# Kernel optimization log

Hardware: AMD Instinct MI355X
Metric: run time of the kernel (lower is better)

Reference implementation:

```python
"""Hybrid bidirectional encoder trunk (DEPTH layers) applied to two request groups with shared weights.

Per layer:
  h = RMSNorm(x)
  one combined input projection h @ w_in -> [NA q,k,v | retention q,k,v,g | branch gate logits A,R]
  branch A: 2-D neighbourhood attention on the 64-wide token grid (8x16 clamped window, learned 2-D relative bias)
  branch R: bidirectional multi-scale retention (chunkwise recurrent, one scan per direction, per-head GroupNorm, swish gate)
  each branch projected to D_MODEL, merged by per-channel sigmoid gates from h, then one output projection; residual add
  h = RMSNorm(x); gated MLP with centred depthwise conv (width 3) between up-projection and activation; residual add
Final RMSNorm.

Inputs : x_prompt (BATCH, SEQ, D_MODEL), x_sample (DEC_BATCH, DEC_SEQ, D_MODEL), weights stacked over DEPTH.
Outputs: (y_prompt (BATCH, SEQ, D_MODEL), y_sample (DEC_BATCH, DEC_SEQ, D_MODEL)).
"""
import jax, jax.numpy as jnp
from jax import lax
import numpy as np

D_MODEL = 1024
BATCH = 16
SEQ = 4096
DEPTH = 4
DEC_BATCH = 1
DEC_SEQ = 16384

GRID_W = 64
NA_HEADS = 8
NA_HEAD_DIM = 64
NA_WIDTH = NA_HEADS * NA_HEAD_DIM
NA_WH = 8
NA_WW = 16
RET_HEADS = 4
RET_QK_DIM = 128
RET_V_DIM = 256
RET_QK_WIDTH = RET_HEADS * RET_QK_DIM
RET_V_WIDTH = RET_HEADS * RET_V_DIM
RET_CHUNK = 128
ROPE_BASE = 10000.0
D_FF = 2816
CONV_WIDTH = 3
EPS = 1e-6
SPLIT_SIZES = (NA_WIDTH, NA_WIDTH, NA_WIDTH,
               RET_QK_WIDTH, RET_QK_WIDTH, RET_V_WIDTH, RET_V_WIDTH,
               D_MODEL, D_MODEL)
D_IN = sum(SPLIT_SIZES)


def rms_norm(x, g):
    xf = x.astype(jnp.float32)
    y = xf * lax.rsqrt(jnp.mean(xf * xf, axis=-1, keepdims=True) + EPS)
    return (y * g.astype(jnp.float32)).astype(x.dtype)


def rope_tables(seq_len):
    inv_freq = ROPE_BASE ** (-jnp.arange(0, RET_QK_DIM, 2, dtype=jnp.float32) / RET_QK_DIM)
    ang = jnp.arange(seq_len, dtype=jnp.float32)[:, None] * inv_freq[None, :]
    return jnp.cos(ang)[:, None, :], jnp.sin(ang)[:, None, :]


def apply_rope(x, cos, sin):
    x1, x2 = jnp.split(x, 2, axis=-1)
    return jnp.concatenate([x1 * cos - x2 * sin, x1 * sin + x2 * cos], axis=-1)


def neighborhood_attention(q, k, v, rel_bias):
    """q,k,v: (B, S, H, dh); rel_bias: (H, 2*NA_WH-1, 2*NA_WW-1). Returns (B, S, H*dh)."""
    B, S, H, dh = q.shape
    rows = S // GRID_W
    wh = min(NA_WH, rows)
    scale = dh ** -0.5
    q = q.reshape(B, rows, GRID_W, H, dh)
    k = k.reshape(B, rows, GRID_W, H, dh)
    v = v.reshape(B, rows, GRID_W, H, dh)
    col = np.arange(GRID_W)
    col_start = np.clip(col - NA_WW // 2, 0, GRID_W - NA_WW)
    col_idx = col_start[:, None] + np.arange(NA_WW)[None, :]
    col_bias_idx = (col_idx - col[:, None]) + (NA_WW - 1)

    def one_row(r):
        rs = jnp.clip(r - wh // 2, 0, rows - wh)
        q_r = lax.dynamic_index_in_dim(q, r, axis=1, keepdims=False)
        k_band = lax.dynamic_slice_in_dim(k, rs, wh, axis=1)
        v_band = lax.dynamic_slice_in_dim(v, rs, wh, axis=1)
        k_win = k_band[:, :, col_idx]
        v_win = v_band[:, :, col_idx]
        s = jnp.einsum('bqhd,bwqchd->bhqwc', q_r, k_win).astype(jnp.float32) * scale
        row_bias_idx = (rs + jnp.arange(wh) - r) + (NA_WH - 1)
        bias = rel_bias[:, row_bias_idx[:, None, None], col_bias_idx[None, :, :]]
        s = s + jnp.transpose(bias, (0, 2, 1, 3)).astype(jnp.float32)[None]
        p = jax.nn.softmax(s.reshape(B, H, GRID_W, wh * NA_WW), axis=-1)
        p = p.reshape(B, H, GRID_W, wh, NA_WW).astype(v.dtype)
        return jnp.einsum('bhqwc,bwqchd->bqhd', p, v_win)

    out = lax.map(one_row, jnp.arange(rows))
    return jnp.transpose(out, (1, 0, 2, 3, 4)).reshape(B, S, H * dh)


def retention_scan(q, k, v, log_gamma, inclusive):
    """Chunkwise recurrent retention, one direction.
    q,k: (B,H,S,dk), v: (B,H,S,dv) float32; log_gamma: (H,). Returns (B,H,S,dv)."""
    B, H, S, dk = q.shape
    dv = v.shape[-1]
    C = RET_CHUNK
    N = S // C
    qc = jnp.transpose(q.reshape(B, H, N, C, dk), (2, 0, 1, 3, 4))
    kc = jnp.transpose(k.reshape(B, H, N, C, dk), (2, 0, 1, 3, 4))
    vc = jnp.transpose(v.reshape(B, H, N, C, dv), (2, 0, 1, 3, 4))
    idx = jnp.arange(C, dtype=jnp.float32)
    diff = idx[:, None] - idx[None, :]
    mask = diff >= 0 if inclusive else diff > 0
    lg = log_gamma[:, None, None]
    d_intra = jnp.where(mask[None], jnp.exp(jnp.maximum(diff, 0.0)[None] * lg), 0.0)
    q_decay = jnp.exp((idx + 1.0)[None, :] * log_gamma[:, None])[None, :, :, None]
    k_decay = jnp.exp((C - 1.0 - idx)[None, :] * log_gamma[:, None])[None, :, :, None]
    chunk_decay = jnp.exp(C * log_gamma)[None, :, None, None]

    def step(state, inp):
        q_i, k_i, v_i = inp
        intra = jnp.einsum('bhid,bhjd->bhij', q_i, k_i) * d_intra[None]
        o = jnp.einsum('bhij,bhjv->bhiv', intra, v_i) + \
            jnp.einsum('bhid,bhdv->bhiv', q_i * q_decay, state)
        state = state * chunk_decay + jnp.einsum('bhjd,bhjv->bhdv', k_i * k_decay, v_i)
        return state, o

    state0 = jnp.zeros((B, H, dk, dv), jnp.float32)
    _, o = lax.scan(step, state0, (qc, kc, vc))
    return jnp.transpose(o, (1, 2, 0, 3, 4)).reshape(B, H, S, dv)


def bidirectional_retention(q, k, v, lg_fwd, lg_bwd):
    """q,k: (B,S,H,dk), v: (B,S,H,dv) float32 -> (B,H,S,dv).
    Decay matrix: gamma_f^(n-m) for m<=n, gamma_b^(m-n) for m>n."""
    q = jnp.transpose(q, (0, 2, 1, 3))
    k = jnp.transpose(k, (0, 2, 1, 3))
    v = jnp.transpose(v, (0, 2, 1, 3))
    fwd = retention_scan(q, k, v, lg_fwd, True)
    bwd = retention_scan(q[:, :, ::-1], k[:, :, ::-1], v[:, :, ::-1], lg_bwd, False)[:, :, ::-1]
    return fwd + bwd


def head_group_norm(o, g):
    mu = jnp.mean(o, axis=-1, keepdims=True)
    var = jnp.mean(jnp.square(o - mu), axis=-1, keepdims=True)
    y = (o - mu) * lax.rsqrt(var + EPS)
    B, H, S, dv = o.shape
    y = jnp.transpose(y, (0, 2, 1, 3)).reshape(B, S, H * dv)
    return y * g.astype(jnp.float32)


def centred_depthwise_conv(u, w):
    up = jnp.pad(u, ((0, 0), (1, 1), (0, 0)))
    return up[:, :-2] * w[0] + up[:, 1:-1] * w[1] + up[:, 2:] * w[2]


def trunk(x, norm_mix_g, w_in, na_rel_bias, ret_decay_fwd, ret_decay_bwd, ret_norm_g,
          w_branch_attn, w_branch_ret, w_out, norm_ffn_g, w_up, ffn_conv_w, w_down, norm_final_g):
    B, S, _ = x.shape
    cos, sin = rope_tables(S)
    split_at = np.cumsum(SPLIT_SIZES)[:-1].tolist()
    for l in range(DEPTH):
        h = rms_norm(x, norm_mix_g[l])
        proj = h @ w_in[l]
        na_q, na_k, na_v, r_q, r_k, r_v, r_g, gate_a, gate_r = jnp.split(proj, split_at, axis=-1)
        a = neighborhood_attention(na_q.reshape(B, S, NA_HEADS, NA_HEAD_DIM),
                                   na_k.reshape(B, S, NA_HEADS, NA_HEAD_DIM),
                                   na_v.reshape(B, S, NA_HEADS, NA_HEAD_DIM),
                                   na_rel_bias[l])
        rq = apply_rope(r_q.astype(jnp.float32).reshape(B, S, RET_HEADS, RET_QK_DIM), cos, sin)
        rk = apply_rope(r_k.astype(jnp.float32).reshape(B, S, RET_HEADS, RET_QK_DIM), cos, sin) * (RET_QK_DIM ** -0.5)
        rv = r_v.astype(jnp.float32).reshape(B, S, RET_HEADS, RET_V_DIM)
        ro = bidirectional_retention(rq, rk, rv,
                                     jax.nn.log_sigmoid(ret_decay_fwd[l].astype(jnp.float32)),
                                     jax.nn.log_sigmoid(ret_decay_bwd[l].astype(jnp.float32)))
        ro = (jax.nn.silu(r_g.astype(jnp.float32)) * head_group_norm(ro, ret_norm_g[l])).astype(x.dtype)
        y_a = a @ w_branch_attn[l]
        y_r = ro @ w_branch_ret[l]
        mixed = jax.nn.sigmoid(gate_a) * y_a + jax.nn.sigmoid(gate_r) * y_r
        x = x + mixed @ w_out[l]
        h = rms_norm(x, norm_ffn_g[l])
        u = centred_depthwise_conv(h @ w_up[l], ffn_conv_w[l])
        gate, val = jnp.split(u, 2, axis=-1)
        x = x + (jax.nn.gelu(gate) * val) @ w_down[l]
    return rms_norm(x, norm_final_g)


def setup_inputs(seed: int = 0) -> dict:
    key = jax.random.key(seed)
    ks = jax.random.split(key, 16)
    f32 = jnp.float32

    def nrm(k, shape, scale):
        return jax.random.normal(k, shape, f32) * scale

    base_decay = jnp.log(2.0 ** (5.0 + jnp.arange(RET_HEADS, dtype=f32)) - 1.0)
    return {
        "x_prompt": nrm(ks[0], (BATCH, SEQ, D_MODEL), 1.0),
        "x_sample": nrm(ks[1], (DEC_BATCH, DEC_SEQ, D_MODEL), 1.0),
        "norm_mix_g": 1.0 + nrm(ks[2], (DEPTH, D_MODEL), 0.02),
        "w_in": nrm(ks[3], (DEPTH, D_MODEL, D_IN), D_MODEL ** -0.5),
        "na_rel_bias": nrm(ks[4], (DEPTH, NA_HEADS, 2 * NA_WH - 1, 2 * NA_WW - 1), 0.1),
        "ret_decay_fwd": base_decay[None, :] + nrm(ks[5], (DEPTH, RET_HEADS), 0.1),
        "ret_decay_bwd": base_decay[None, :] + nrm(ks[6], (DEPTH, RET_HEADS), 0.1),
        "ret_norm_g": 1.0 + nrm(ks[7], (DEPTH, RET_V_WIDTH), 0.02),
        "w_branch_attn": nrm(ks[8], (DEPTH, NA_WIDTH, D_MODEL), NA_WIDTH ** -0.5),
        "w_branch_ret": nrm(ks[9], (DEPTH, RET_V_WIDTH, D_MODEL), RET_V_WIDTH ** -0.5),
        "w_out": nrm(ks[10], (DEPTH, D_MODEL, D_MODEL), D_MODEL ** -0.5),
        "norm_ffn_g": 1.0 + nrm(ks[11], (DEPTH, D_MODEL), 0.02),
        "w_up": nrm(ks[12], (DEPTH, D_MODEL, 2 * D_FF), D_MODEL ** -0.5),
        "ffn_conv_w": nrm(ks[13], (DEPTH, CONV_WIDTH, 2 * D_FF), CONV_WIDTH ** -0.5),
        "w_down": nrm(ks[14], (DEPTH, D_FF, D_MODEL), D_FF ** -0.5),
        "norm_final_g": 1.0 + nrm(ks[15], (D_MODEL,), 0.02),
    }


def reference(x_prompt, x_sample, norm_mix_g, w_in, na_rel_bias, ret_decay_fwd, ret_decay_bwd,
              ret_norm_g, w_branch_attn, w_branch_ret, w_out, norm_ffn_g, w_up, ffn_conv_w,
              w_down, norm_final_g):
    y_prompt = trunk(x_prompt, norm_mix_g, w_in, na_rel_bias, ret_decay_fwd, ret_decay_bwd, ret_norm_g,
                     w_branch_attn, w_branch_ret, w_out, norm_ffn_g, w_up, ffn_conv_w, w_down, norm_final_g)
    y_sample = trunk(x_sample, norm_mix_g, w_in, na_rel_bias, ret_decay_fwd, ret_decay_bwd, ret_norm_g,
                     w_branch_attn, w_branch_ret, w_out, norm_ffn_g, w_up, ffn_conv_w, w_down, norm_final_g)
    return (y_prompt, y_sample)
```

## Files before the change

### kernel.hip

```cpp
#include <hip/hip_runtime.h>
#include <hip/hip_cooperative_groups.h>
#include <cstdio>
namespace cg = cooperative_groups;

#define LAS __attribute__((address_space(3)))
typedef unsigned short bf16_t;
typedef short bf16x8 __attribute__((ext_vector_type(8)));
typedef short bf16x4 __attribute__((ext_vector_type(4)));
typedef float f32x4 __attribute__((ext_vector_type(4)));
typedef float f32x16 __attribute__((ext_vector_type(16)));
typedef unsigned u32x4 __attribute__((ext_vector_type(4)));
typedef unsigned u32x2 __attribute__((ext_vector_type(2)));

constexpr int D = 1024, MG = 16384, NPROJ = 5120, NPT = 2048, DFF = 2816, DFF2 = 5632, DEPTH = 4, NGROUPS = 5, DIN = 6656;
constexpr float EPS = 1e-6f;
constexpr int NTHREADS = 512;
constexpr int LDS_RSTD_OFF = 131072 + 1024;
constexpr int LDS_BYTES = 131072 + 1024 + 8192;

constexpr size_t WS_CTL = 0;
constexpr size_t WS_LG2 = 32768;
constexpr size_t WS_ROWSS1 = 262144;
constexpr size_t WS_ROWSS2 = WS_ROWSS1 + (size_t)MG * 16 * 4;
constexpr size_t WS_COSN = WS_ROWSS2 + (size_t)MG * 16 * 4;
// ... 91 lines not shown
#define PG8_WAIT_V(n) asm volatile("s_waitcnt vmcnt(" #n ")" ::: "memory")
#define PG8_WAIT_L(n) asm volatile("s_waitcnt lgkmcnt(" #n ")" ::: "memory")
#define PG8_BAR __builtin_amdgcn_s_barrier()
#define PG8_SCHED __builtin_amdgcn_sched_barrier(0)
    Unit cur, nxt; int ui = 0;
    if (!S.next(0, cur)) return;
    cur.idx = 0;
    f32x4 acc[2][2][4][2];
#pragma unroll
    for (int a = 0; a < 2; ++a)
#pragma unroll
        for (int b = 0; b < 2; ++b)
#pragma unroll
            for (int m = 0; m < 4; ++m)
#pragma unroll
                for (int n = 0; n < 2; ++n) acc[a][b][m][n] = (f32x4){0.f, 0.f, 0.f, 0.f};
    bf16x8 At[4][2], B0[2][2], B1[2][2];
    const char* cA = (const char*)g.A + (size_t)cur.pm * tstep; const char* cB = (const char*)g.Bt + (size_t)cur.pn * tstep;
    S.a_ready(cur);
    PG8_STAGE(PG8_SB(0, 0), cB, voffB); PG8_STAGE(PG8_SA(0, 0), cA, voffA); PG8_STAGE(PG8_SB(0, 1), cB + hstep, voffB); PG8_STAGE(PG8_SA(0, 1), cA + hstep, voffA);
    if (wr == 1) PG8_BAR;
    PG8_WAIT_V(4); PG8_BAR;
    PG8_STAGE(PG8_SB(1, 0), cB + kstep, voffB); PG8_STAGE(PG8_SA(1, 0), cA + kstep, voffA); PG8_STAGE(PG8_SB(1, 1), cB + hstep + kstep, voffB);
    PG8_WAIT_V(6); PG8_BAR;
    for (;;) {
        const bool has_next = S.next(ui + 1, nxt); nxt.idx = ui + 1;
        const char* nA = has_next ? (const char*)g.A + (size_t)nxt.pm * tstep : cA; const char* nB = has_next ? (const char*)g.Bt + (size_t)nxt.pn * tstep : cB;
        for (int t = 0; t < nt; t += 2) {
            const bool last = (t == nt - 2);
            const char* a1 = cA + (size_t)(t + 1) * kstep;
            const char* a2 = last ? nA : cA + (size_t)(t + 2) * kstep; const char* b2 = last ? nB : cB + (size_t)(t + 2) * kstep;
            const char* a3 = a2 + kstep; const char* b3 = b2 + kstep;
            if (last && has_next) S.a_ready(nxt);
            PG8_LDB(B0, 0, 0); PG8_SCHED; PG8_LDA(At, 0, 0); PG8_STAGE(PG8_SA(1, 1), a1 + hstep, voffA);
            PG8_WAIT_L(8); PG8_BAR; PG8_WAIT_L(0); PG8_MMA(0, 0, At, B0); PG8_BAR; PG8_SCHED;
            PG8_LDB(B1, 0, 1); PG8_STAGE(PG8_SB(0, 0), b2, voffB);
            PG8_BAR; PG8_WAIT_L(0); PG8_MMA(0, 1, At, B1); PG8_BAR;
            PG8_LDA(At, 0, 1); PG8_STAGE(PG8_SA(0, 0), a2, voffA);
            PG8_BAR; PG8_WAIT_L(0); PG8_MMA(1, 0, At, B0); PG8_BAR; PG8_SCHED;
            PG8_STAGE(PG8_SB(0, 1), b2 + hstep, voffB);
            PG8_WAIT_V(6); PG8_BAR; PG8_MMA(1, 1, At, B1); PG8_BAR;
            PG8_LDB(B0, 1, 0); PG8_SCHED; PG8_LDA(At, 1, 0); PG8_STAGE(PG8_SA(0, 1), a2 + hstep, voffA);
            PG8_WAIT_L(8); PG8_BAR; PG8_WAIT_L(0); PG8_MMA(0, 0, At, B0); PG8_BAR; PG8_SCHED;
            PG8_LDB(B1, 1, 1); PG8_STAGE(PG8_SB(1, 0), b3, voffB);
            PG8_BAR; PG8_WAIT_L(0); PG8_MMA(0, 1, At, B1); PG8_BAR;
            PG8_LDA(At, 1, 1); PG8_STAGE(PG8_SA(1, 0), a3, voffA);
            PG8_BAR; PG8_WAIT_L(0); PG8_MMA(1, 0, At, B0); PG8_BAR; PG8_SCHED;
            PG8_STAGE(PG8_SB(1, 1), b3 + hstep, voffB);
            PG8_WAIT_V(6); PG8_BAR; PG8_MMA(1, 1, At, B1); PG8_BAR;
        }
        E(acc, cur, wr, wc, fr, fq); S.done(cur);
        if (!has_next) break;
#pragma unroll
        for (int a = 0; a < 2; ++a)
#pragma unroll
            for (int b = 0; b < 2; ++b)
#pragma unroll
                for (int m = 0; m < 4; ++m)
#pragma unroll
                    for (int n = 0; n < 2; ++n) acc[a][b][m][n] = (f32x4){0.f, 0.f, 0.f, 0.f};
        cur = nxt; cA = nA; cB = nB; ++ui;
    }
    PG8_WAIT_V(0);
    if (wr == 0) PG8_BAR;
    PG8_BAR;
#undef PG8_SA
#undef PG8_SB
#undef PG8_STAGE
#undef PG8_LDA
#undef PG8_LDB
#undef PG8_MMA
#undef PG8_WAIT_V
#undef PG8_WAIT_L
#undef PG8_BAR
#undef PG8_SCHED
}

struct EpiRowScale {
    static constexpr bool PERM = true;
    bf16_t* O; int ldc; const LAS float* rl;
    __device__ __forceinline__ void operator()(const f32x4 (&acc)[2][2][4][2], const Unit& u, int wr, int wc, int fr, int fq) const {
        const int row0 = u.pm * BM + wr * 64 + fr, col0 = u.pn * BM + wc * 32 + 8 * fq;
#pragma unroll
        for (int ai = 0; ai < 2; ++ai)
#pragma unroll
            for (int m = 0; m < 4; ++m) { const int row = row0 + ai * HALF + m * 16; const float rs = rl[u.idx * 256 + wr * 64 + fr + ai * HALF + m * 16];
                bf16_t* rowp = O + (size_t)row * ldc + col0;
#pragma unroll
                for (int bj = 0; bj < 2; ++bj) { const f32x4 v0 = acc[ai][bj][m][0] * rs, v1 = acc[ai][bj][m][1] * rs;
                    u32x4 w; w.x = cvt_pk_bf16(v0[0], v0[1]); w.y = cvt_pk_bf16(v0[2], v0[3]); w.z = cvt_pk_bf16(v1[0], v1[1]); w.w = cvt_pk_bf16(v1[2], v1[3]);
                    *(u32x4*)(rowp + bj * HALF) = w; } }
    }
};
struct EpiColScale {
    static constexpr bool PERM = true;
    bf16_t* O; int ldc; const LAS float* rl;
    __device__ __forceinline__ void operator()(const f32x4 (&acc)[2][2][4][2], const Unit& u, int wr, int wc, int fr, int fq) const {
        const int row0 = u.pm * BM + wr * 64 + fr, col0 = u.pn * BM + wc * 32 + 8 * fq;
        f32x4 sc[2][2];
#pragma unroll
        for (int bj = 0; bj < 2; ++bj)
#pragma unroll
            for (int n = 0; n < 2; ++n) sc[bj][n] = *(const LAS f32x4*)(rl + u.idx * 256 + wc * 32 + 8 * fq + bj * HALF + 4 * n);
#pragma unroll
        for (int ai = 0; ai < 2; ++ai)
#pragma unroll
            for (int m = 0; m < 4; ++m) { const int row = row0 + ai * HALF + m * 16; bf16_t* rowp = O + (size_t)row * ldc + col0;
#pragma unroll
                for (int bj = 0; bj < 2; ++bj) { const f32x4 v0 = acc[ai][bj][m][0] * sc[bj][0], v1 = acc[ai][bj][m][1] * sc[bj][1];
                    u32x4 w; w.x = cvt_pk_bf16(v0[0], v0[1]); w.y = cvt_pk_bf16(v0[2], v0[3]); w.z = cvt_pk_bf16(v1[0], v1[1]); w.w = cvt_pk_bf16(v1[2], v1[3]);
                    *(u32x4*)(rowp + bj * HALF) = w; } }
    }
};
struct EpiGate {
    static constexpr bool PERM = true;
    const bf16_t* gate; const bf16_t* addsrc; bf16_t* O;
    __device__ __forceinline__ void operator()(const f32x4 (&acc)[2][2][4][2], const Unit& u, int wr, int wc, int fr, int fq) const {
        const int row0 = u.pm * BM + wr * 64 + fr, col0 = u.pn * BM + wc * 32 + 8 * fq;
#pragma unroll
        for (int ai = 0; ai < 2; ++ai)
#pragma unroll
            for (int m = 0; m < 4; ++m) { const int row = row0 + ai * HALF + m * 16;
#pragma unroll
                for (int bj = 0; bj < 2; ++bj) { const int col = col0 + bj * HALF;
                    float gf[8], r[8]; unpack8(*(const u32x4*)(gate + (size_t)row * NPROJ + col), gf);
                    const f32x4 v0 = acc[ai][bj][m][0], v1 = acc[ai][bj][m][1];
#pragma unroll
                    for (int j = 0; j < 4; ++j) { r[j] = v0[j] * sigmoidf_(gf[j]); r[4 + j] = v1[j] * sigmoidf_(gf[4 + j]); }
                    if (addsrc) { float af[8]; unpack8(*(const u32x4*)(addsrc + (size_t)row * D + col), af);
#pragma unroll
                        for (int j = 0; j < 8; ++j) r[j] += af[j]; }
                    *(u32x4*)(O + (size_t)row * D + col) = pack8(r); } }
    }
};
struct EpiResid {
    static constexpr bool PERM = true;
    bf16_t* xb; float* rowss;
    __device__ __forceinline__ void operator()(const f32x4 (&acc)[2][2][4][2], const Unit& u, int wr, int wc, int fr, int fq) const {
        const int row0 = u.pm * BM + wr * 64 + fr, col0 = u.pn * BM + wc * 32 + 8 * fq;
#pragma unroll
        for (int ai = 0; ai < 2; ++ai)
#pragma unroll
            for (int m = 0; m < 4; ++m) { const int row = row0 + ai * HALF + m * 16; float ss = 0.f;
#pragma unroll
                for (int bj = 0; bj < 2; ++bj) { const size_t off = (size_t)row * D + col0 + bj * HALF;
                    float b[8], r[8]; unpack8(*(const u32x4*)(xb + off), b);
                    const f32x4 v0 = acc[ai][bj][m][0], v1 = acc[ai][bj][m][1];
#pragma unroll
                    for (int j = 0; j < 4; ++j) { b[j] += v0[j]; b[4 + j] += v1[j]; }
                    const u32x4 w = pack8(b);
                    *(u32x4*)(xb + off) = w;
                    unpack8(w, r);
#pragma unroll
                    for (int j = 0; j < 8; ++j) ss += r[j] * r[j]; }
                { const int ln = fr + 16 * fq; ss += shx(ss, 16, ln); ss += shx(ss, 32, ln); }
                if (fq == 0) rowss[(size_t)row * 16 + u.pn * 4 + wc] = ss; }
    }
};
}

template <class Sched> __device__ __forceinline__ void fill_rstd(LAS float* rl, const float* rowss, const Sched& S, bool by_col) {
    const int tid = otid();
    for (int e = tid; e < 8 * 256; e += NTHREADS) { pg8::Unit u; const int i = e >> 8;
        if (S.next(i, u)) { const int r = (by_col ? u.pn : u.pm) * 256 + (e & 255); rl[e] = rsqrtf(sum16(rowss + (size_t)r * 16) * (1.0f / 1024.0f) + EPS); } }
    __syncthreads();
}

__device__ __forceinline__ int win_srccol(int nd) {
    if (nd < 1024) return nd;
    if (nd < 1536) return 1536 + (nd - 1024);
    if (nd < 2048) return 2048 + (nd - 1536);
    if (nd < 3072) return 3584 + (nd - 2048);
    if (nd < 4096) return 4608 + (nd - 3072);
    if (nd < 5120) return 5632 + (nd - 4096);
    nd -= 5120;
    if (nd < 512) return 1024 + nd;
    if (nd < 1024) return 2048 + (nd - 512);
    return 2560 + (nd - 1024);
}
__device__ __forceinline__ void conv_tile(const float* __restrict__ src, int ld_src, int k0, int nsrc0, bf16_t* dst, int ldd, int ndst0, const float* gsc, LAS float* tile) {
    const int t = otid();
#pragma unroll
    for (int i = 0; i < 2; ++i) { const int r = (t >> 4) + 32 * i, c = (t & 15) * 4;
        const float4 v = *(const float4*)(src + (size_t)(k0 + r) * ld_src + nsrc0 + c);
        const float s = gsc ? gsc[k0 + r] : 1.0f;
        tile[r * 65 + c] = v.x * s; tile[r * 65 + c + 1] = v.y * s; tile[r * 65 + c + 2] = v.z * s; tile[r * 65 + c + 3] = v.w * s; }
    __syncthreads();
    { const int n = t >> 3, k8 = (t & 7) * 8; float f[8];
#pragma unroll
      for (int j = 0; j < 8; ++j) f[j] = tile[(k8 + j) * 65 + n];
      *(u32x4*)(dst + (size_t)(ndst0 + n) * ldd + k0 + k8) = pack8(f); }
    __syncthreads();
}
__device__ __forceinline__ void phase_prologue(const Params& P, LAS unsigned char* lds) {
    LAS float* tile = (LAS float*)lds;
    constexpr int T_IN = 16 * 112, T_A = 8 * 16, T_R = 16 * 16, T_O = 16 * 16, T_UP = 16 * 88, T_D = 44 * 16, T_L = T_IN + T_A + T_R + T_O + T_UP + T_D;
    for (int job = blockIdx.x; job < T_L * DEPTH; job += ogrid()) {
        const int l = job / T_L; int r = job % T_L;
        unsigned char* wl = P.ws + WS_W + (size_t)l * W_LAYER;
        if (r < T_IN) { const int kt = r / 112, ntile = r % 112; conv_tile(P.w_in + (size_t)l * D * DIN, DIN, kt * 64, win_srccol(ntile * 64), (bf16_t*)(wl + W_IN_OFF), 1024, ntile * 64, P.norm_mix_g + l * D, tile); continue; }
        r -= T_IN;
        if (r < T_A) { const int kt = r / 16, ntile = r % 16; conv_tile(P.w_ba + (size_t)l * 512 * D, D, kt * 64, ntile * 64, (bf16_t*)(wl + W_A_OFF), 512, ntile * 64, nullptr, tile); continue; }
        r -= T_A;
        if (r < T_R) { const int kt = r / 16, ntile = r % 16; conv_tile(P.w_br + (size_t)l * D * D, D, kt * 64, ntile * 64, (bf16_t*)(wl + W_R_OFF), 1024, ntile * 64, nullptr, tile); continue; }
        r -= T_R;
        if (r < T_O) { const int kt = r / 16, ntile = r % 16; conv_tile(P.w_out + (size_t)l * D * D, D, kt * 64, ntile * 64, (bf16_t*)(wl + W_O_OFF), 1024, ntile * 64, nullptr, tile); continue; }
        r -= T_O;
        if (r < T_UP) { const int kt = r / 88, ntile = r % 88; conv_tile(P.w_up + (size_t)l * D * DFF2, DFF2, kt * 64, ntile * 64, (bf16_t*)(wl + W_UP_OFF), 1024, ntile * 64, P.norm_ffn_g + l * D, tile); continue; }
        r -= T_UP;
        { const int kt = r / 16, ntile = r % 16; conv_tile(P.w_down + (size_t)l * DFF * D, D, kt * 64, ntile * 64, (bf16_t*)(wl + W_D_OFF), DFF, ntile * 64, nullptr, tile); }
    }
    if (blockIdx.x == 0 && otid() < DEPTH * 4) { const int i = otid(); float* tab = (float*)(P.ws + WS_LG2);
        tab[2 * i] = -log1pf(expf(-P.dec_f[i])) * 1.4426950408889634f; tab[2 * i + 1] = -log1pf(expf(-P.dec_b[i])) * 1.4426950408889634f; }
    float* cosN = (float*)(P.ws + WS_COSN); float* sinN = (float*)(P.ws + WS_SINN); float* cosT = (float*)(P.ws + WS_COST); float* sinT = (float*)(P.ws + WS_SINT);
    for (int idx = blockIdx.x * NTHREADS + otid(); idx < 16384 * 64; idx += ogrid() * NTHREADS) {
        const int pos = idx >> 6, i = idx & 63;
        const float invf = powf(10000.0f, -(float)i / 64.0f);
        const float ang = (float)pos * invf;
        const float c = cosf(ang), s = sinf(ang);
        cosN[idx] = c; sinN[idx] = s; cosT[(size_t)i * 16384 + pos] = c; sinT[(size_t)i * 16384 + pos] = s;
    }
}

__device__ __forceinline__ void phase_init(const float* __restrict__ xin, bf16_t* xb, float* rowss1, float* rowss2) {
    const int tid = otid(), lane = tid & 63, nw = ogrid() * 8;
    for (int row = blockIdx.x * 8 + (tid >> 6); row < MG; row += nw) {
        const float4* p = (const float4*)(xin + (size_t)row * D); float ss = 0.f;
#pragma unroll
        for (int i = 0; i < 4; ++i) { const float4 v = p[lane + 64 * i];
            u32x2 w; w.x = cvt_pk_bf16(v.x, v.y); w.y = cvt_pk_bf16(v.z, v.w); *(u32x2*)(xb + (size_t)row * D + (lane + 64 * i) * 4) = w;
            const float a0 = bf_lo(w.x), a1 = bf_hi(w.x), a2 = bf_lo(w.y), a3 = bf_hi(w.y); ss += a0 * a0 + a1 * a1 + a2 * a2 + a3 * a3; }
        ss = wave_sum(ss, lane);
        if (lane < 16) rowss1[(size_t)row * 16 + lane] = lane == 0 ? ss : 0.f;
    }
}
__device__ __forceinline__ void phase_final(const bf16_t* __restrict__ xb, float* xo, const float* rowss1, const float* __restrict__ gfin) {
    const int tid = otid(), lane = tid & 63, nw = ogrid() * 8;
// ... 88 lines not shown
#pragma unroll
            for (int rg = 0; rg < 16; ++rg) { const int kc = 32 * chalf + (rg & 3) + 8 * (rg >> 2) + 4 * hh;
                const bool valid = (kc >= cs[qh]) && (kc < cs[qh] + 16);
                const float sv = fmaf(x[rg], 0.18033688011112042f, bias[brow + kc - qc + 15]) + (valid ? 0.f : -__builtin_inff());
                x[rg] = sv; mt = fmaxf(mt, sv); }
            mt = fmaxf(mt, shx(mt, 32, lane));
            const float mnew = fmaxf(mrun[qh], mt), alpha = __builtin_amdgcn_exp2f(mrun[qh] - mnew);
            const bool grew = mnew > mrun[qh];
            mrun[qh] = mnew;
            float ps = 0.f;
#pragma unroll
            for (int rg = 0; rg < 16; ++rg) { const float p = __builtin_amdgcn_exp2f(x[rg] - mnew); x[rg] = p; ps += p; }
            lrun[qh] = lrun[qh] * alpha + ps;
            if (__builtin_amdgcn_ballot_w64(grew) != 0ull) { O[qh][0] *= alpha; O[qh][1] *= alpha; }
#pragma unroll
            for (int s2 = 0; s2 < 2; ++s2) {
                u32x4 pw; pw.x = cvt_pk_bf16(x[8 * s2 + 0], x[8 * s2 + 1]); pw.y = cvt_pk_bf16(x[8 * s2 + 2], x[8 * s2 + 3]); pw.z = cvt_pk_bf16(x[8 * s2 + 4], x[8 * s2 + 5]); pw.w = cvt_pk_bf16(x[8 * s2 + 6], x[8 * s2 + 7]);
                const bf16x8 pb = __builtin_bit_cast(bf16x8, pw);
#pragma unroll
                for (int dt = 0; dt < 2; ++dt) { u32x4 aw; aw.x = cur.v[dt][s2][0].x; aw.y = cur.v[dt][s2][0].y; aw.z = cur.v[dt][s2][1].x; aw.w = cur.v[dt][s2][1].y;
                    O[qh][dt] = mfma32(__builtin_bit_cast(bf16x8, aw), pb, O[qh][dt]); } }
        }
        cur = nxt;
    }
#pragma unroll
    for (int qh = 0; qh < 2; ++qh) { const float inv = 1.0f / (lrun[qh] + shx(lrun[qh], 32, lane));
#pragma unroll
        for (int dt = 0; dt < 2; ++dt)
#pragma unroll
            for (int g4 = 0; g4 < 4; ++g4) { u32x2 pw; pw.x = cvt_pk_bf16(O[qh][dt][4 * g4] * inv, O[qh][dt][4 * g4 + 1] * inv); pw.y = cvt_pk_bf16(O[qh][dt][4 * g4 + 2] * inv, O[qh][dt][4 * g4 + 3] * inv);
                *(LAS u32x2*)(Otile + (32 * qh + c) * 72 + dt * 32 + 8 * g4 + 4 * hh) = pw; } }
#pragma unroll
    for (int i = 0; i < 8; ++i) { const int id = lane + 64 * i, q = id >> 3, d8 = (id & 7) * 8;
        *(u32x4*)(aout + (size_t)(qtok0 + q) * 512 + h * 64 + d8) = *(const LAS u32x4*)(Otile + q * 72 + d8); }
}

constexpr int KT_STRIDE = 136;
__device__ __forceinline__ void r1_item(const bf16_t* __restrict__ projT, bf16_t* stloc, const float* __restrict__ cosT, const float* __restrict__ sinT, float lgf2, float lgb2, int item, int seqlen, LAS unsigned char* lds) {
    const int tid = otid(), w = __builtin_amdgcn_readfirstlane(tid >> 6), lane = tid & 63, c = lane & 31, hh = lane >> 5;
    const int ch = item >> 2, h = item & 3, tok0 = ch * 128, pos0 = tok0 % seqlen;
    LAS bf16_t* KTf = (LAS bf16_t*)lds; LAS bf16_t* KTb = (LAS bf16_t*)(lds + 128 * KT_STRIDE * 2);
    const float scale = 0.08838834764831845f;
    bf16x8 af[8];
    { const bf16_t* vp = projT + (size_t)(1024 + h * 256 + 32 * w + c) * MG + tok0 + 8 * hh;
#pragma unroll
      for (int s = 0; s < 8; ++s) af[s] = *(const bf16x8*)(vp + 16 * s); }
#pragma unroll
    for (int it = 0; it < 2; ++it) {
        const int id = tid + NTHREADS * it, d = id >> 4, t8 = id & 15;
        float k1[8], k2[8];
        unpack8(*(const u32x4*)(projT + (size_t)(512 + h * 128 + d) * MG + tok0 + 8 * t8), k1);
        unpack8(*(const u32x4*)(projT + (size_t)(512 + h * 128 + d + 64) * MG + tok0 + 8 * t8), k2);
        const f32x4 c0 = *(const f32x4*)(cosT + (size_t)d * 16384 + pos0 + 8 * t8), c1 = *(const f32x4*)(cosT + (size_t)d * 16384 + pos0 + 8 * t8 + 4);
        const f32x4 s0 = *(const f32x4*)(sinT + (size_t)d * 16384 + pos0 + 8 * t8), s1 = *(const f32x4*)(sinT + (size_t)d * 16384 + pos0 + 8 * t8 + 4);
        float f1[8], f2[8], b1[8], b2[8];
#pragma unroll
        for (int j = 0; j < 8; ++j) { const float cv = j < 4 ? c0[j & 3] : c1[j & 3], sv = j < 4 ? s0[j & 3] : s1[j & 3];
            const float r1 = (k1[j] * cv - k2[j] * sv) * scale, r2 = (k1[j] * sv + k2[j] * cv) * scale;
            const int tl = 8 * t8 + j; const float df = __builtin_amdgcn_exp2f((float)(127 - tl) * lgf2), db = __builtin_amdgcn_exp2f((float)tl * lgb2);
            f1[j] = r1 * df; f2[j] = r2 * df; b1[j] = r1 * db; b2[j] = r2 * db; }
        *(LAS u32x4*)(KTf + d * KT_STRIDE + 8 * t8) = pack8(f1); *(LAS u32x4*)(KTf + (d + 64) * KT_STRIDE + 8 * t8) = pack8(f2);
        *(LAS u32x4*)(KTb + d * KT_STRIDE + 8 * t8) = pack8(b1); *(LAS u32x4*)(KTb + (d + 64) * KT_STRIDE + 8 * t8) = pack8(b2);
    }
    __syncthreads();
#pragma unroll
    for (int dir = 0; dir < 2; ++dir) {
        LAS bf16_t* KT = dir ? KTb : KTf;
// ... 119 lines not shown
#pragma unroll
    for (int s = 0; s < 8; ++s) { const bf16x8 a = asf[s];
#pragma unroll
        for (int q = 0; q < 4; ++q) { const bf16x8 b = *(const LAS bf16x8*)(Ql + (32 * q + c) * KT_STRIDE + 16 * s + 8 * hh); acc[q] = mfma32(a, b, acc[q]); } }
#pragma unroll
    for (int q = 0; q < 4; ++q) { const int n = 32 * q + c; const float f = __builtin_amdgcn_exp2f((float)(n + 1) * lgf2); acc[q] *= f; }
#pragma unroll
    for (int s = 0; s < 8; ++s) { const bf16x8 a = avt[s];
#pragma unroll
        for (int q = 0; q < 4; ++q) { const bf16x8 b = *(const LAS bf16x8*)(Pl + (32 * q + c) * KT_STRIDE + 16 * s + 8 * hh); acc[q] = mfma32(a, b, acc[q]); } }
#pragma unroll
    for (int q = 0; q < 4; ++q) { float s1 = 0.f, s2 = 0.f;
#pragma unroll
        for (int i = 0; i < 16; ++i) { s1 += acc[q][i]; s2 += acc[q][i] * acc[q][i]; }
        s1 += shx(s1, 32, lane); s2 += shx(s2, 32, lane);
        if (hh == 0) { stat[(w * 128 + 32 * q + c) * 2] = s1; stat[(w * 128 + 32 * q + c) * 2 + 1] = s2; } }
    __syncthreads();
#pragma unroll
    for (int q = 0; q < 4; ++q) { float s1 = 0.f, s2 = 0.f; const int n = 32 * q + c;
#pragma unroll
        for (int k = 0; k < 8; ++k) { s1 += stat[(k * 128 + n) * 2]; s2 += stat[(k * 128 + n) * 2 + 1]; }
        const float mu = s1 * (1.0f / 256.0f); float var = s2 * (1.0f / 256.0f) - mu * mu; var = var < 0.f ? 0.f : var; const float rs = rsqrtf(var + EPS);
#pragma unroll
        for (int g4 = 0; g4 < 4; ++g4) { u32x2 pw; pw.x = cvt_pk_bf16((acc[q][4 * g4] - mu) * rs, (acc[q][4 * g4 + 1] - mu) * rs); pw.y = cvt_pk_bf16((acc[q][4 * g4 + 2] - mu) * rs, (acc[q][4 * g4 + 3] - mu) * rs);
            *(LAS u32x2*)(Ol + n * OL_STRIDE + 32 * w + 8 * g4 + 4 * hh) = pw; } }
    __syncthreads();
#pragma unroll
    for (int it = 0; it < 8; ++it) { const int id = tid + NTHREADS * it, tq = id >> 5, d8 = (id & 31) * 8;
        float y[8], rg[8], o[8]; unpack8(*(const LAS u32x4*)(Ol + tq * OL_STRIDE + d8), y);
        unpack8(*(const u32x4*)(proj + (size_t)(tok0 + tq) * NPROJ + 2048 + h * 256 + d8), rg);
        const f32x4 g0 = *(const f32x4*)(gn + h * 256 + d8), g1 = *(const f32x4*)(gn + h * 256 + d8 + 4);
#pragma unroll
        for (int j = 0; j < 8; ++j) { const float gv = j < 4 ? g0[j & 3] : g1[j & 3]; o[j] = rg[j] * sigmoidf_(rg[j]) * y[j] * gv; }
        *(u32x4*)(ro + (size_t)(tok0 + tq) * D + h * 256 + d8) = pack8(o); }
    __syncthreads();
}


#define XB_TMO      128
#define XB_XCNT(j)  (256  + 64 * (j))
#define XB_XSUB(j)  (1280 + 64 * (j))
#define XB_XGEN(j)  (2304 + 64 * (j))
#define XB_TOP      3328
#define XB_TOPGEN   3392
#define XCD_BAR_WORDS 3456
#define XB_SPIN_CAP (1u << 22)
__device__ __forceinline__ unsigned xb_ld(unsigned* p)              { return __hip_atomic_load(p, __ATOMIC_RELAXED, __HIP_MEMORY_SCOPE_AGENT); }
__device__ __forceinline__ unsigned xb_add(unsigned* p, unsigned v) { return __hip_atomic_fetch_add(p, v, __ATOMIC_RELAXED, __HIP_MEMORY_SCOPE_AGENT); }
__device__ __forceinline__ unsigned xb_xcc_id() { return (unsigned)__builtin_amdgcn_s_getreg((3 << 11) | 20) & 0xFu; }
#define XB_SPIN(cond, bar) do { unsigned _sp = 0; while (cond) { __builtin_amdgcn_s_sleep(1); \
    if ((++_sp & 255u) == 0u) { if (xb_ld(&(bar)[XB_TMO])) break; if (_sp > XB_SPIN_CAP) { atomicAdd(&(bar)[XB_TMO], 1u); break; } } } } while (0)
struct XcdBarrier { unsigned* bar; unsigned x; volatile LAS unsigned* st; };
__device__ __forceinline__ XcdBarrier xcd_barrier_post(unsigned* bar, volatile LAS unsigned* st) {
    XcdBarrier b; b.bar = bar; b.x = xb_xcc_id(); b.st = st;
    if (threadIdx.x == 0) (void)xb_add(&bar[XB_XCNT(b.x)], 1u);
    return b;
}
__device__ __forceinline__ void xcd_barrier_complete(unsigned* bar, unsigned x, unsigned& nloc, unsigned& nx) {
    const unsigned G = gridDim.x * gridDim.y * gridDim.z;
    unsigned sum, cnt, mine, sp = 0u;
    for (;;) {
        sum = 0u; cnt = 0u; mine = 0u;
#pragma unroll
        for (unsigned j = 0; j < 16; ++j) { const unsigned c = xb_ld(&bar[XB_XCNT(j)]); sum += c; cnt += (c > 0u) ? 1u : 0u; mine = (j == x) ? c : mine; }
        if (sum == G) break;
        __builtin_amdgcn_s_sleep(1);
        if ((++sp & 255u) == 0u) { if (xb_ld(&bar[XB_TMO])) break; if (sp > XB_SPIN_CAP) { atomicAdd(&bar[XB_TMO], 1u); break; } }
// ... 42 lines not shown
    __syncthreads();
    (void)xcd_barrier_post((unsigned*)(P.ws + WS_CTL), xst);

    phase_prologue(P, lds);
    grid.sync();
    XBAR();

    for (int grp = 0; grp < NGROUPS; ++grp) {
        const float* xin = grp < 4 ? P.x_prompt + (size_t)grp * MG * D : P.x_sample;
        float* xo = P.out + (size_t)grp * MG * D;
        const int seqlen = grp < 4 ? 4096 : 16384;
        phase_init(xin, WSP(bf16_t, WS_XB), WSP(float, WS_ROWSS1), WSP(float, WS_ROWSS2));
        XBAR();
        for (int l = 0; l < DEPTH; ++l) {
            const size_t wl = WS_W + (size_t)l * W_LAYER;
            { pg8::Gemm g{WSP(bf16_t, WS_XB), WSP(const bf16_t, wl + W_IN_OFF), MG, NPROJ, D}; pg8::StaticOrder S; S.init(MG, NPROJ, G, bid);
              LAS float* rl = (LAS float*)(lds + LDS_RSTD_OFF); fill_rstd(rl, WSP(float, WS_ROWSS1), S, false);
              pg8::EpiRowScale E{WSP(bf16_t, WS_PROJ), NPROJ, rl}; pg8::gemm_phase(lds, g, S, E); }
            { pg8::Gemm g{WSP(const bf16_t, wl + W_IN_OFF + (size_t)NPROJ * D * 2), WSP(bf16_t, WS_XB), NPT, MG, D}; pg8::StaticOrder S; S.init(NPT, MG, G, bid);
              LAS float* rl = (LAS float*)(lds + LDS_RSTD_OFF); fill_rstd(rl, WSP(float, WS_ROWSS1), S, true);
              pg8::EpiColScale E{WSP(bf16_t, WS_PROJT), MG, rl}; pg8::gemm_phase(lds, g, S, E); }
            XBAR();
            { { const int tid = otid(), wv = __builtin_amdgcn_readfirstlane(tid >> 6), ln = tid & 63;
                for (int it = bid * 8 + wv; it < 2048; it += G * 8) na_item(WSP(bf16_t, WS_PROJ), WSP(bf16_t, WS_PROJT), WSP(bf16_t, WS_A), P.na_rel_bias + (size_t)l * 8 * 465, it, seqlen, lds, wv, ln);
                __syncthreads(); }
              for (int it = bid; it < 512; it += G) { const int h = it & 3;
                  const float* tab = WSP(const float, WS_LG2) + (l * 4 + h) * 2; const float lgf2 = tab[0], lgb2 = tab[1];
                  r1_item(WSP(bf16_t, WS_PROJT), WSP(bf16_t, WS_STLOC), WSP(float, WS_COST), WSP(float, WS_SINT), lgf2, lgb2, it, seqlen, lds); } }
            XBAR();
            phase_scan(WSP(bf16_t, WS_STLOC), WSP(bf16_t, WS_ST), P.dec_f + l * 4, P.dec_b + l * 4, seqlen);
            XBAR();
            for (int it = bid; it < 512; it += G) { const int h = it & 3;
                const float* tab = WSP(const float, WS_LG2) + (l * 4 + h) * 2; const float lgf2 = tab[0], lgb2 = tab[1];
                r3_item(WSP(bf16_t, WS_PROJ), WSP(bf16_t, WS_PROJT), WSP(bf16_t, WS_ST), WSP(bf16_t, WS_RO), WSP(float, WS_COSN), WSP(float, WS_SINN), P.ret_norm_g + (size_t)l * 1024, lgf2, lgb2, it, seqlen, lds); }
            XBAR();
            { pg8::Gemm g{WSP(bf16_t, WS_A), WSP(const bf16_t, wl + W_A_OFF), MG, D, 512}; pg8::StaticOrder S; S.init(MG, D, G, bid);
              pg8::EpiGate E{WSP(bf16_t, WS_PROJ) + 3072, nullptr, WSP(bf16_t, WS_TMP)}; pg8::gemm_phase(lds, g, S, E); }
            { pg8::Gemm g{WSP(bf16_t, WS_RO), WSP(const bf16_t, wl + W_R_OFF), MG, D, D}; pg8::StaticOrder S; S.init(MG, D, G, bid);
              pg8::EpiGate E{WSP(bf16_t, WS_PROJ) + 4096, WSP(bf16_t, WS_TMP), WSP(bf16_t, WS_MIXED)}; pg8::gemm_phase(lds, g, S, E); }
            XBAR();
            { pg8::Gemm g{WSP(bf16_t, WS_MIXED), WSP(const bf16_t, wl + W_O_OFF), MG, D, D}; pg8::StaticOrder S; S.init(MG, D, G, bid);
              pg8::EpiResid E{WSP(bf16_t, WS_XB), WSP(float, WS_ROWSS2)}; pg8::gemm_phase(lds, g, S, E); }
            XBAR();
            { pg8::Gemm g{WSP(bf16_t, WS_XB), WSP(const bf16_t, wl + W_UP_OFF), MG, DFF2, D}; pg8::StaticOrder S; S.init(MG, DFF2, G, bid);
              LAS float* rl = (LAS float*)(lds + LDS_RSTD_OFF); fill_rstd(rl, WSP(float, WS_ROWSS2), S, false);
              pg8::EpiRowScale E{WSP(bf16_t, WS_PROJ), DFF2, rl}; pg8::gemm_phase(lds, g, S, E); }
            XBAR();
            phase_convact(WSP(bf16_t, WS_PROJ), WSP(bf16_t, WS_STLOC), P.conv_w + (size_t)l * 3 * DFF2, seqlen, WSP(float, WS_ROWSS2));
            XBAR();
            { pg8::Gemm g{WSP(bf16_t, WS_STLOC), WSP(const bf16_t, wl + W_D_OFF), MG, D, DFF}; pg8::StaticOrder S; S.init(MG, D, G, bid);
              pg8::EpiResid E{WSP(bf16_t, WS_XB), WSP(float, WS_ROWSS1)}; pg8::gemm_phase(lds, g, S, E); }
            XBAR();
        }
        phase_final(WSP(bf16_t, WS_XB), xo, WSP(float, WS_ROWSS1), P.norm_final_g);
        XBAR();
    }
}

extern "C" void kernel_launch(void* const* d_in, const int* in_sizes, int n_in, void* d_out, int out_size, void* d_ws, size_t ws_size, hipStream_t stream) {
    static int grid_blocks = 0;
    if (grid_blocks == 0) {
        if (n_in != 16 || ws_size < WS_END) { fprintf(stderr, "kernel_launch: unexpected n_in %d or ws_size %zu (< %zu)\n", n_in, ws_size, (size_t)WS_END); grid_blocks = -1; return; }
        int dev = 0, cus = 0, per_cu = 0;
        hipGetDevice(&dev);
        hipDeviceGetAttribute(&cus, hipDeviceAttributeMultiprocessorCount, dev);
        if (hipFuncSetAttribute((const void*)fwd_megakernel, hipFuncAttributeMaxDynamicSharedMemorySize, LDS_BYTES) != hipSuccess) { fprintf(stderr, "kernel_launch: hipFuncSetAttribute failed\n"); grid_blocks = -1; return; }
        hipOccupancyMaxActiveBlocksPerMultiprocessor(&per_cu, (const void*)fwd_megakernel, NTHREADS, LDS_BYTES);
        if (per_cu < 1) { fprintf(stderr, "kernel_launch: occupancy query says %d blocks per CU\n", per_cu); per_cu = 1; }
        (void)hipGetLastError();
        grid_blocks = cus;
    }
    if (grid_blocks < 0) return;
// ... 11 lines not shown
```

Before: 19.00 ms.

## Fuse attention and retention branch projections into one concatenated-K GEMM

The NA output and retention output now go into one buffer of width 1536, and their projection weights are packed into one K-concatenated weight matrix. This replaces two GEMMs, a temp write and a re-read with a single GEMM. Midway through the K loop (after the NA half), the accumulator is rescaled by sigmoid(gA)/sigmoid(gR), so the final epilogue only has to multiply by sigmoid(gR). This removes one pass over the temp buffer and an extra GEMM phase. The cost is gate loads in the middle of the loop and some numerical risk from the ratio rescale.

```diff
diff --git a/kernel.hip b/kernel.hip
--- a/kernel.hip
+++ b/kernel.hip
@@ -147,6 +147,7 @@
             const char* a2 = last ? nA : cA + (size_t)(t + 2) * kstep; const char* b2 = last ? nB : cB + (size_t)(t + 2) * kstep;
             const char* a3 = a2 + kstep; const char* b3 = b2 + kstep;
             if (last && has_next) S.a_ready(nxt);
+            if constexpr (Epi::MID > 0) { if (t == Epi::MID) E.mid(acc, cur, wr, wc, fr, fq); }
             PG8_LDB(B0, 0, 0); PG8_SCHED; PG8_LDA(At, 0, 0); PG8_STAGE(PG8_SA(1, 1), a1 + hstep, voffA);
             PG8_WAIT_L(8); PG8_BAR; PG8_WAIT_L(0); PG8_MMA(0, 0, At, B0); PG8_BAR; PG8_SCHED;
             PG8_LDB(B1, 0, 1); PG8_STAGE(PG8_SB(0, 0), b2, voffB);
@@ -192,7 +193,7 @@
 }
 
 struct EpiRowScale {
-    static constexpr bool PERM = true;
+    static constexpr bool PERM = true; static constexpr int MID = 0;
     bf16_t* O; int ldc; const LAS float* rl;
     __device__ __forceinline__ void operator()(const f32x4 (&acc)[2][2][4][2], const Unit& u, int wr, int wc, int fr, int fq) const {
         const int row0 = u.pm * BM + wr * 64 + fr, col0 = u.pn * BM + wc * 32 + 8 * fq;
@@ -208,7 +209,7 @@
     }
 };
 struct EpiColScale {
-    static constexpr bool PERM = true;
+    static constexpr bool PERM = true; static constexpr int MID = 0;
     bf16_t* O; int ldc; const LAS float* rl;
     __device__ __forceinline__ void operator()(const f32x4 (&acc)[2][2][4][2], const Unit& u, int wr, int wc, int fr, int fq) const {
         const int row0 = u.pm * BM + wr * 64 + fr, col0 = u.pn * BM + wc * 32 + 8 * fq;
@@ -228,7 +229,7 @@
     }
 };
 struct EpiGate {
-    static constexpr bool PERM = true;
+    static constexpr bool PERM = true; static constexpr int MID = 0;
     const bf16_t* gate; const bf16_t* addsrc; bf16_t* O;
     __device__ __forceinline__ void operator()(const f32x4 (&acc)[2][2][4][2], const Unit& u, int wr, int wc, int fr, int fq) const {
         const int row0 = u.pm * BM + wr * 64 + fr, col0 = u.pn * BM + wc * 32 + 8 * fq;
@@ -248,8 +249,40 @@
                     *(u32x4*)(O + (size_t)row * D + col) = pack8(r); } }
     }
 };
+struct EpiMerge {
+    static constexpr bool PERM = true; static constexpr int MID = 8;
+    const bf16_t* ga; const bf16_t* gr; bf16_t* O;
+    __device__ __forceinline__ void mid(f32x4 (&acc)[2][2][4][2], const Unit& u, int wr, int wc, int fr, int fq) const {
+        const int row0 = u.pm * BM + wr * 64 + fr, col0 = u.pn * BM + wc * 32 + 8 * fq;
+#pragma unroll
+        for (int ai = 0; ai < 2; ++ai)
+#pragma unroll
+            for (int m = 0; m < 4; ++m) { int row = row0 + ai * HALF + m * 16; asm volatile("" : "+v"(row));
+#pragma unroll
+                for (int bj = 0; bj < 2; ++bj) { const size_t off = (size_t)row * NPROJ + col0 + bj * HALF;
+                    float fa[8], fb[8]; unpack8(*(const u32x4*)(ga + off), fa); unpack8(*(const u32x4*)(gr + off), fb);
+#pragma unroll
+                    for (int j = 0; j < 8; ++j) { const float rt = (1.0f + __builtin_amdgcn_exp2f(fb[j] * -1.4426950408889634f)) * __builtin_amdgcn_rcpf(1.0f + __builtin_amdgcn_exp2f(fa[j] * -1.4426950408889634f));
+                        if (j < 4) acc[ai][bj][m][0][j] *= rt; else acc[ai][bj][m][1][j - 4] *= rt; } }
+                asm volatile("" ::: "memory"); }
+    }
+    __device__ __forceinline__ void operator()(const f32x4 (&acc)[2][2][4][2], const Unit& u, int wr, int wc, int fr, int fq) const {
+        const int row0 = u.pm * BM + wr * 64 + fr, col0 = u.pn * BM + wc * 32 + 8 * fq;
+#pragma unroll
+        for (int ai = 0; ai < 2; ++ai)
+#pragma unroll
+            for (int m = 0; m < 4; ++m) { const int row = row0 + ai * HALF + m * 16;
+#pragma unroll
+                for (int bj = 0; bj < 2; ++bj) { const int col = col0 + bj * HALF;
+                    float gf[8], r[8]; unpack8(*(const u32x4*)(gr + (size_t)row * NPROJ + col), gf);
+                    const f32x4 v0 = acc[ai][bj][m][0], v1 = acc[ai][bj][m][1];
+#pragma unroll
+                    for (int j = 0; j < 4; ++j) { r[j] = v0[j] * sigmoidf_(gf[j]); r[4 + j] = v1[j] * sigmoidf_(gf[4 + j]); }
+                    *(u32x4*)(O + (size_t)row * D + col) = pack8(r); } }
+    }
+};
 struct EpiResid {
-    static constexpr bool PERM = true;
+    static constexpr bool PERM = true; static constexpr int MID = 0;
     bf16_t* xb; float* rowss;
     __device__ __forceinline__ void operator()(const f32x4 (&acc)[2][2][4][2], const Unit& u, int wr, int wc, int fr, int fq) const {
         const int row0 = u.pm * BM + wr * 64 + fr, col0 = u.pn * BM + wc * 32 + 8 * fq;
@@ -293,7 +326,7 @@
     if (nd < 1024) return 2048 + (nd - 512);
     return 2560 + (nd - 1024);
 }
-__device__ __forceinline__ void conv_tile(const float* __restrict__ src, int ld_src, int k0, int nsrc0, bf16_t* dst, int ldd, int ndst0, const float* gsc, LAS float* tile) {
+__device__ __forceinline__ void conv_tile(const float* __restrict__ src, int ld_src, int k0, int nsrc0, bf16_t* dst, int ldd, int ndst0, const float* gsc, LAS float* tile, int kdst0 = 0) {
     const int t = otid();
 #pragma unroll
     for (int i = 0; i < 2; ++i) { const int r = (t >> 4) + 32 * i, c = (t & 15) * 4;
@@ -304,7 +337,7 @@
     { const int n = t >> 3, k8 = (t & 7) * 8; float f[8];
 #pragma unroll
       for (int j = 0; j < 8; ++j) f[j] = tile[(k8 + j) * 65 + n];
-      *(u32x4*)(dst + (size_t)(ndst0 + n) * ldd + k0 + k8) = pack8(f); }
+      *(u32x4*)(dst + (size_t)(ndst0 + n) * ldd + kdst0 + k0 + k8) = pack8(f); }
     __syncthreads();
 }
 __device__ __forceinline__ void phase_prologue(const Params& P, LAS unsigned char* lds) {
@@ -315,9 +348,9 @@
         unsigned char* wl = P.ws + WS_W + (size_t)l * W_LAYER;
         if (r < T_IN) { const int kt = r / 112, ntile = r % 112; conv_tile(P.w_in + (size_t)l * D * DIN, DIN, kt * 64, win_srccol(ntile * 64), (bf16_t*)(wl + W_IN_OFF), 1024, ntile * 64, P.norm_mix_g + l * D, tile); continue; }
         r -= T_IN;
-        if (r < T_A) { const int kt = r / 16, ntile = r % 16; conv_tile(P.w_ba + (size_t)l * 512 * D, D, kt * 64, ntile * 64, (bf16_t*)(wl + W_A_OFF), 512, ntile * 64, nullptr, tile); continue; }
+        if (r < T_A) { const int kt = r / 16, ntile = r % 16; conv_tile(P.w_ba + (size_t)l * 512 * D, D, kt * 64, ntile * 64, (bf16_t*)(wl + W_A_OFF), 1536, ntile * 64, nullptr, tile, 0); continue; }
         r -= T_A;
-        if (r < T_R) { const int kt = r / 16, ntile = r % 16; conv_tile(P.w_br + (size_t)l * D * D, D, kt * 64, ntile * 64, (bf16_t*)(wl + W_R_OFF), 1024, ntile * 64, nullptr, tile); continue; }
+        if (r < T_R) { const int kt = r / 16, ntile = r % 16; conv_tile(P.w_br + (size_t)l * D * D, D, kt * 64, ntile * 64, (bf16_t*)(wl + W_A_OFF), 1536, ntile * 64, nullptr, tile, 512); continue; }
         r -= T_R;
         if (r < T_O) { const int kt = r / 16, ntile = r % 16; conv_tile(P.w_out + (size_t)l * D * D, D, kt * 64, ntile * 64, (bf16_t*)(wl + W_O_OFF), 1024, ntile * 64, nullptr, tile); continue; }
         r -= T_O;
@@ -472,7 +505,7 @@
                 *(LAS u32x2*)(Otile + (32 * qh + c) * 72 + dt * 32 + 8 * g4 + 4 * hh) = pw; } }
 #pragma unroll
     for (int i = 0; i < 8; ++i) { const int id = lane + 64 * i, q = id >> 3, d8 = (id & 7) * 8;
-        *(u32x4*)(aout + (size_t)(qtok0 + q) * 512 + h * 64 + d8) = *(const LAS u32x4*)(Otile + q * 72 + d8); }
+        *(u32x4*)(aout + (size_t)(qtok0 + q) * 1536 + h * 64 + d8) = *(const LAS u32x4*)(Otile + q * 72 + d8); }
 }
 
 constexpr int KT_STRIDE = 136;
@@ -658,7 +691,7 @@
         const f32x4 g0 = *(const f32x4*)(gn + h * 256 + d8), g1 = *(const f32x4*)(gn + h * 256 + d8 + 4);
 #pragma unroll
         for (int j = 0; j < 8; ++j) { const float gv = j < 4 ? g0[j & 3] : g1[j & 3]; o[j] = rg[j] * sigmoidf_(rg[j]) * y[j] * gv; }
-        *(u32x4*)(ro + (size_t)(tok0 + tq) * D + h * 256 + d8) = pack8(o); }
+        *(u32x4*)(ro + (size_t)(tok0 + tq) * 1536 + 512 + h * 256 + d8) = pack8(o); }
     __syncthreads();
 }
 
@@ -767,12 +800,10 @@
             XBAR();
             for (int it = bid; it < 512; it += G) { const int h = it & 3;
                 const float* tab = WSP(const float, WS_LG2) + (l * 4 + h) * 2; const float lgf2 = tab[0], lgb2 = tab[1];
-                r3_item(WSP(bf16_t, WS_PROJ), WSP(bf16_t, WS_PROJT), WSP(bf16_t, WS_ST), WSP(bf16_t, WS_RO), WSP(float, WS_COSN), WSP(float, WS_SINN), P.ret_norm_g + (size_t)l * 1024, lgf2, lgb2, it, seqlen, lds); }
+                r3_item(WSP(bf16_t, WS_PROJ), WSP(bf16_t, WS_PROJT), WSP(bf16_t, WS_ST), WSP(bf16_t, WS_A), WSP(float, WS_COSN), WSP(float, WS_SINN), P.ret_norm_g + (size_t)l * 1024, lgf2, lgb2, it, seqlen, lds); }
             XBAR();
-            { pg8::Gemm g{WSP(bf16_t, WS_A), WSP(const bf16_t, wl + W_A_OFF), MG, D, 512}; pg8::StaticOrder S; S.init(MG, D, G, bid);
-              pg8::EpiGate E{WSP(bf16_t, WS_PROJ) + 3072, nullptr, WSP(bf16_t, WS_TMP)}; pg8::gemm_phase(lds, g, S, E); }
-            { pg8::Gemm g{WSP(bf16_t, WS_RO), WSP(const bf16_t, wl + W_R_OFF), MG, D, D}; pg8::StaticOrder S; S.init(MG, D, G, bid);
-              pg8::EpiGate E{WSP(bf16_t, WS_PROJ) + 4096, WSP(bf16_t, WS_TMP), WSP(bf16_t, WS_MIXED)}; pg8::gemm_phase(lds, g, S, E); }
+            { pg8::Gemm g{WSP(bf16_t, WS_A), WSP(const bf16_t, wl + W_A_OFF), MG, D, 1536}; pg8::StaticOrder S; S.init(MG, D, G, bid);
+              pg8::EpiMerge E{WSP(bf16_t, WS_PROJ) + 3072, WSP(bf16_t, WS_PROJ) + 4096, WSP(bf16_t, WS_MIXED)}; pg8::gemm_phase(lds, g, S, E); }
             XBAR();
             { pg8::Gemm g{WSP(bf16_t, WS_MIXED), WSP(const bf16_t, wl + W_O_OFF), MG, D, D}; pg8::StaticOrder S; S.init(MG, D, G, bid);
               pg8::EpiResid E{WSP(bf16_t, WS_XB), WSP(float, WS_ROWSS2)}; pg8::gemm_phase(lds, g, S, E); }
```

Result: no change. 18.63 ms (-1.9%).
